# Kernel optimization log

Measured on AMD Instinct MI355X. Metric: run time of the kernel, lower is better.

## Reference

```python
import math
import jax, jax.numpy as jnp
from jax import lax

D_MODEL = 2048
BATCH = 16
SEQ = 256
DEPTH = 4
DEC_BATCH = 8
DEC_SEQ = 2048
PAST_LEN = 512

GRID_W = 64
HEAD_DIM = 128
ATTN_Q_HEADS = 8
ATTN_KV_HEADS = 2
DIFF_HEADS = 4
DIFF_QK_DIM = 64
DIFF_V_DIM = 128
FOURIER_GROUPS = 4
FOURIER_GROUP_DIM = 128
MIX_WIDTH = ATTN_Q_HEADS * HEAD_DIM + DIFF_HEADS * DIFF_V_DIM + FOURIER_GROUPS * FOURIER_GROUP_DIM
D_FF = 4 * D_MODEL
ROPE_THETA = 10000.0
Q_BLOCK = 128
EPS = 1e-6
N_MOD = 6

W_QA = ATTN_Q_HEADS * HEAD_DIM
W_KA = ATTN_KV_HEADS * HEAD_DIM
W_VA = ATTN_KV_HEADS * HEAD_DIM
W_QB = DIFF_HEADS * 2 * DIFF_QK_DIM
W_KB = DIFF_HEADS * 2 * DIFF_QK_DIM
W_VB = DIFF_HEADS * DIFF_V_DIM
W_F = FOURIER_GROUPS * FOURIER_GROUP_DIM
IN_WIDTH = W_QA + W_KA + W_VA + W_QB + W_KB + W_VB + W_F


def rms_norm(x, g):
    xf = x.astype(jnp.float32)
    y = xf * lax.rsqrt(jnp.mean(jnp.square(xf), axis=-1, keepdims=True) + EPS)
    return (y * g.astype(jnp.float32)).astype(x.dtype)


def adaln(cond, w_ada_l, b_ada_l):
    m = jax.nn.silu(cond) @ w_ada_l + b_ada_l
    return jnp.split(m[:, None, :], N_MOD, axis=-1)


def axial_rope_tables(n_tokens, rot_dim):
    rows = n_tokens // GRID_W
    row = jnp.repeat(jnp.arange(rows), GRID_W).astype(jnp.float32)
    col = jnp.tile(jnp.arange(GRID_W), rows).astype(jnp.float32)
    nf = rot_dim // 4
    inv = ROPE_THETA ** (-jnp.arange(nf, dtype=jnp.float32) / nf)
    ang = jnp.concatenate([row[:, None] * inv, col[:, None] * inv], axis=-1)
    return jnp.cos(ang), jnp.sin(ang)


def apply_axial_rope(x, cos, sin):
    half = x.shape[-1] // 2
    nf = half // 2
    shape = (1, cos.shape[0]) + (1,) * (x.ndim - 3) + (half,)
    cos = cos.reshape(shape)
    sin = sin.reshape(shape)
    xf = x.astype(jnp.float32)

    def rot(xh, c, s):
        x1, x2 = xh[..., :nf], xh[..., nf:]
        return jnp.concatenate([x1 * c - x2 * s, x2 * c + x1 * s], axis=-1)

    out_r = rot(xf[..., :half], cos[..., :nf], sin[..., :nf])
    out_c = rot(xf[..., half:], cos[..., nf:], sin[..., nf:])
    return jnp.concatenate([out_r, out_c], axis=-1).astype(x.dtype)


def sweep_query_blocks(fn, q):
    b, t = q.shape[:2]
    nb = t // Q_BLOCK
    qb = jnp.moveaxis(q.reshape((b, nb, Q_BLOCK) + q.shape[2:]), 1, 0)
    ob = jnp.moveaxis(lax.map(fn, qb), 0, 1)
    return ob.reshape((b, t) + ob.shape[3:])


def gqa_attention(q, k, v):
    b, t, hq, d = q.shape
    hkv = k.shape[2]
    g = hq // hkv
    scale = d ** -0.5
    qg = q.reshape(b, t, hkv, g, d)

    def blk(qb):
        s = jnp.einsum('bqhgd,bkhd->bhgqk', qb, k).astype(jnp.float32) * scale
        p = jax.nn.softmax(s, axis=-1)
        return jnp.einsum('bhgqk,bkhd->bqhgd', p.astype(v.dtype), v)

    return sweep_query_blocks(blk, qg).reshape(b, t, hq * d)


def diff_attention(q, k, v, lam):
    scale = q.shape[-1] ** -0.5

    def blk(qb):
        s = jnp.einsum('bqhcd,bkhcd->bhcqk', qb, k).astype(jnp.float32) * scale
        p = jax.nn.softmax(s, axis=-1)
        pd = p[:, :, 0] - lam * p[:, :, 1]
        return jnp.einsum('bhqk,bkhd->bqhd', pd.astype(v.dtype), v)

    return sweep_query_blocks(blk, q)


def fourier_mix(f, w_fourier_l):
    b, t, _ = f.shape
    fg = f.reshape(b, t, FOURIER_GROUPS, FOURIER_GROUP_DIM).astype(jnp.float32)
    spec = jnp.fft.fft2(fg, axes=(1, 3), norm="ortho").real.astype(f.dtype)
    out = jnp.einsum('btgc,gcd->btgd', spec, w_fourier_l)
    return out.reshape(b, t, W_F)


def project(h, w_in_l, qn_a, kn_a, qn_b, kn_b):
    b, t, _ = h.shape
    z = h @ w_in_l
    i0 = W_QA
    i1 = i0 + W_KA
    i2 = i1 + W_VA
    i3 = i2 + W_QB
    i4 = i3 + W_KB
    i5 = i4 + W_VB
    qa = z[..., :i0].reshape(b, t, ATTN_Q_HEADS, HEAD_DIM)
    ka = z[..., i0:i1].reshape(b, t, ATTN_KV_HEADS, HEAD_DIM)
    va = z[..., i1:i2].reshape(b, t, ATTN_KV_HEADS, HEAD_DIM)
    qb = z[..., i2:i3].reshape(b, t, DIFF_HEADS, 2, DIFF_QK_DIM)
    kb = z[..., i3:i4].reshape(b, t, DIFF_HEADS, 2, DIFF_QK_DIM)
    vb = z[..., i4:i5].reshape(b, t, DIFF_HEADS, DIFF_V_DIM)
    f = z[..., i5:]
    return (rms_norm(qa, qn_a), rms_norm(ka, kn_a), va,
            rms_norm(qb, qn_b), rms_norm(kb, kn_b), vb, f)


def trunk_layer(x, cond, lambda_init, ctx, rope, lw):
    (w_ada_l, b_ada_l, norm_mix_g_l, norm_mlp_g_l, w_in_l, q_norm_a_l, k_norm_a_l,
     q_norm_b_l, k_norm_b_l, lambda_q1_l, lambda_k1_l, lambda_q2_l, lambda_k2_l,
     subln_g_l, w_fourier_l, w_out_l, w_mlp_in_l, w_mlp_out_l) = lw
    shift1, scale1, gate1, shift2, scale2, gate2 = adaln(cond, w_ada_l, b_ada_l)

    h = rms_norm(x, norm_mix_g_l) * (1.0 + scale1) + shift1
    qa, ka, va, qb, kb, vb, f = project(h, w_in_l, q_norm_a_l, k_norm_a_l, q_norm_b_l, k_norm_b_l)
    ctx_out = (ka, va, kb, vb)

    if ctx is None:
        keys_a, vals_a, keys_b, vals_b = ka, va, kb, vb
    else:
        (cos_a, sin_a), (cos_b, sin_b) = rope
        qa = apply_axial_rope(qa, cos_a, sin_a)
        qb = apply_axial_rope(qb, cos_b, sin_b)
        keys_a = jnp.concatenate([apply_axial_rope(ka, cos_a, sin_a), ctx[0].astype(ka.dtype)], axis=1)
        vals_a = jnp.concatenate([va, ctx[1].astype(va.dtype)], axis=1)
        keys_b = jnp.concatenate([apply_axial_rope(kb, cos_b, sin_b), ctx[2].astype(kb.dtype)], axis=1)
        vals_b = jnp.concatenate([vb, ctx[3].astype(vb.dtype)], axis=1)

    out_a = gqa_attention(qa, keys_a, vals_a)

    lam = (jnp.exp(jnp.sum(lambda_q1_l.astype(jnp.float32) * lambda_k1_l.astype(jnp.float32)))
           - jnp.exp(jnp.sum(lambda_q2_l.astype(jnp.float32) * lambda_k2_l.astype(jnp.float32)))
           + lambda_init)
    ob = diff_attention(qb, keys_b, vals_b, lam)
    ob = rms_norm(ob, subln_g_l) * (1.0 - lambda_init)
    out_b = ob.reshape(ob.shape[0], ob.shape[1], W_VB)

    out_c = fourier_mix(f, w_fourier_l)

    mix = jnp.concatenate([out_a, out_b, out_c], axis=-1) @ w_out_l
    x = x + gate1 * mix

    h2 = rms_norm(x, norm_mlp_g_l) * (1.0 + scale2) + shift2
    mlp = jnp.square(jax.nn.relu(h2 @ w_mlp_in_l)) @ w_mlp_out_l
    x = x + gate2 * mlp
    return x, ctx_out


def setup_inputs(seed: int = 0) -> dict:
    key = jax.random.key(seed)
    ks = jax.random.split(key, 32)
    f32 = jnp.float32
    nrm = lambda k, shape, s: jax.random.normal(k, shape, f32) * s
    gain = lambda k, shape: 1.0 + 0.02 * jax.random.normal(k, shape, f32)
    return {
        "x_prompt": nrm(ks[0], (BATCH, SEQ, D_MODEL), 1.0),
        "x_sample": nrm(ks[1], (DEC_BATCH, DEC_SEQ, D_MODEL), 1.0),
        "cache_attn_k": nrm(ks[2], (DEC_BATCH, DEPTH, PAST_LEN, ATTN_KV_HEADS, HEAD_DIM), 1.0),
        "cache_attn_v": nrm(ks[3], (DEC_BATCH, DEPTH, PAST_LEN, ATTN_KV_HEADS, HEAD_DIM), 1.0),
        "cache_diff_k": nrm(ks[4], (DEC_BATCH, DEPTH, PAST_LEN, DIFF_HEADS, 2, DIFF_QK_DIM), 1.0),
        "cache_diff_v": nrm(ks[5], (DEC_BATCH, DEPTH, PAST_LEN, DIFF_HEADS, DIFF_V_DIM), 1.0),
        "c": nrm(ks[6], (DEC_BATCH, D_MODEL), 1.0),
        "c_ctx": nrm(ks[7], (D_MODEL,), 1.0),
        "w_ada": nrm(ks[8], (DEPTH, D_MODEL, N_MOD * D_MODEL), D_MODEL ** -0.5),
        "b_ada": nrm(ks[9], (DEPTH, N_MOD * D_MODEL), 0.01),
        "norm_mix_g": gain(ks[10], (DEPTH, D_MODEL)),
        "norm_mlp_g": gain(ks[11], (DEPTH, D_MODEL)),
        "w_in": nrm(ks[12], (DEPTH, D_MODEL, IN_WIDTH), D_MODEL ** -0.5),
        "q_norm_a": gain(ks[13], (DEPTH, HEAD_DIM)),
        "k_norm_a": gain(ks[14], (DEPTH, HEAD_DIM)),
        "q_norm_b": gain(ks[15], (DEPTH, DIFF_QK_DIM)),
        "k_norm_b": gain(ks[16], (DEPTH, DIFF_QK_DIM)),
        "lambda_q1": nrm(ks[17], (DEPTH, DIFF_QK_DIM), 0.1),
        "lambda_k1": nrm(ks[18], (DEPTH, DIFF_QK_DIM), 0.1),
        "lambda_q2": nrm(ks[19], (DEPTH, DIFF_QK_DIM), 0.1),
        "lambda_k2": nrm(ks[20], (DEPTH, DIFF_QK_DIM), 0.1),
        "subln_g": gain(ks[21], (DEPTH, DIFF_V_DIM)),
        "w_fourier": nrm(ks[22], (DEPTH, FOURIER_GROUPS, FOURIER_GROUP_DIM, FOURIER_GROUP_DIM), FOURIER_GROUP_DIM ** -0.5),
        "w_out": nrm(ks[23], (DEPTH, MIX_WIDTH, D_MODEL), MIX_WIDTH ** -0.5),
        "w_mlp_in": nrm(ks[24], (DEPTH, D_MODEL, D_FF), D_MODEL ** -0.5),
        "w_mlp_out": nrm(ks[25], (DEPTH, D_FF, D_MODEL), D_FF ** -0.5),
    }


def reference(x_prompt, x_sample, cache_attn_k, cache_attn_v, cache_diff_k, cache_diff_v, c,
              c_ctx, w_ada, b_ada, norm_mix_g, norm_mlp_g, w_in, q_norm_a, k_norm_a, q_norm_b,
              k_norm_b, lambda_q1, lambda_k1, lambda_q2, lambda_k2, subln_g, w_fourier, w_out,
              w_mlp_in, w_mlp_out):
    n_lat = x_sample.shape[1]
    rope = (axial_rope_tables(n_lat, HEAD_DIM), axial_rope_tables(n_lat, DIFF_QK_DIM))
    cond_ctx = c_ctx[None, :]

    xp = x_prompt
    xs = x_sample
    ka_list, va_list, kb_list, vb_list = [], [], [], []
    for l in range(DEPTH):
        lw = (w_ada[l], b_ada[l], norm_mix_g[l], norm_mlp_g[l], w_in[l], q_norm_a[l], k_norm_a[l],
              q_norm_b[l], k_norm_b[l], lambda_q1[l], lambda_k1[l], lambda_q2[l], lambda_k2[l],
              subln_g[l], w_fourier[l], w_out[l], w_mlp_in[l], w_mlp_out[l])
        lambda_init = 0.8 - 0.6 * math.exp(-0.3 * l)
        xp, (ka, va, kb, vb) = trunk_layer(xp, cond_ctx, lambda_init, None, None, lw)
        ka_list.append(ka)
        va_list.append(va)
        kb_list.append(kb)
        vb_list.append(vb)
        ctx = (cache_attn_k[:, l], cache_attn_v[:, l], cache_diff_k[:, l], cache_diff_v[:, l])
        xs, _ = trunk_layer(xs, c, lambda_init, ctx, rope, lw)

    state_attn_k = jnp.stack(ka_list, axis=1)
    state_attn_v = jnp.stack(va_list, axis=1)
    state_diff_k = jnp.stack(kb_list, axis=1)
    state_diff_v = jnp.stack(vb_list, axis=1)
    return (xp, xs, state_attn_k, state_attn_v, state_diff_k, state_diff_v)
```

## Files before the change

kernel.hip:

```cpp
#include <hip/hip_runtime.h>
#include <stdint.h>
#include <stdio.h>


typedef unsigned short bf16_t;
typedef short bf16x8 __attribute__((ext_vector_type(8)));
typedef float f32x4 __attribute__((ext_vector_type(4)));
typedef float f32x2 __attribute__((ext_vector_type(2)));
typedef unsigned u32x4 __attribute__((ext_vector_type(4)));
typedef unsigned u32x2 __attribute__((ext_vector_type(2)));

constexpr int D = 2048, NB_CTX = 16, T_CTX = 256, NB_LAT = 8, T_LAT = 2048, DEPTH = 4, PAST = 512;
constexpr int M_CTX = NB_CTX * T_CTX;
constexpr int M_LAT = NB_LAT * T_LAT;
constexpr int M_ALL = M_CTX + M_LAT;
constexpr int S_LAT = T_LAT + PAST;
constexpr int N_IN = 4096;
constexpr int N_INRAW = 3584;
constexpr int DFF = 8192;
constexpr int NMOD = 6 * D;
constexpr int NCOND = 9;
constexpr float EPS = 1e-6f;
constexpr size_t OUT_X = 0;
constexpr size_t OUT_SAK = (size_t)M_ALL * D;
constexpr size_t OUT_SAV = OUT_SAK + (size_t)NB_CTX * DEPTH * T_CTX * 256;
constexpr size_t OUT_SDK = OUT_SAV + (size_t)NB_CTX * DEPTH * T_CTX * 256;
constexpr size_t OUT_SDV = OUT_SDK + (size_t)NB_CTX * DEPTH * T_CTX * 512;
constexpr size_t OUT_END = OUT_SDV + (size_t)NB_CTX * DEPTH * T_CTX * 512;

constexpr size_t MiB = (size_t)1 << 20;
constexpr size_t WS_CTL = 0;
constexpr size_t WS_BT_IN = 1 * MiB;
constexpr size_t WS_BT_OUT = 65 * MiB;
constexpr size_t WS_BT_MI = 97 * MiB;
constexpr size_t WS_BT_MO = 225 * MiB;
constexpr size_t WS_DFT_L = 353 * MiB;
// ... 396 lines not shown
        const bf16_t* kal = p.KAL + (size_t)(l * NB_LAT + b) * S_LAT * 256; const bf16_t* val = p.VAL + (size_t)(l * NB_LAT + b) * S_LAT * 256;
        const bf16_t* kbl = p.KBL + (size_t)(l * NB_LAT + b) * S_LAT * 512; const bf16_t* vbl = p.VBL + (size_t)(l * NB_LAT + b) * S_LAT * 512;
        {   ZOff oa{1 << 30, 1, 0, 128}, ob{1 << 30, 4, 0, 128}, oc{1 << 30, 1, 0, (long)T_LAT * S_LAT};
            hipLaunchKernelGGL((k_gemm<true, 0, false>), dim3(S_LAT / 128, T_LAT / 128, 8), dim3(256), 0, st, p.QA + row0 * 1024, 1024L, oa, kal, 256L, ob, (void*)ZF, (long)S_LAT, oc, 128, (const float*)nullptr);
            const long nr = 8L * T_LAT; hipLaunchKernelGGL(k_softmax, dim3((unsigned)(nr / 4)), dim3(256), 0, st, ZF, PB, S_LAT, scA, nr);
            ZOff pa{1 << 30, 1, 0, (long)T_LAT * S_LAT}, pb{1 << 30, 4, 0, 128}, pc{1 << 30, 1, 0, 128};
            hipLaunchKernelGGL((k_gemm<false, 3, false>), dim3(1, T_LAT / 128, 8), dim3(256), 0, st, PB, (long)S_LAT, pa, val, 256L, pb, (void*)(p.MIX + row0 * D), (long)D, pc, S_LAT, (const float*)nullptr); }
        {   ZOff oa{1 << 30, 1, 0, 64}, ob{1 << 30, 1, 0, 64}, oc{1 << 30, 1, 0, (long)T_LAT * S_LAT};
            hipLaunchKernelGGL((k_gemm<true, 0, false>), dim3(S_LAT / 128, T_LAT / 128, 8), dim3(256), 0, st, p.QB + row0 * 512, 512L, oa, kbl, 512L, ob, (void*)ZF, (long)S_LAT, oc, 64, (const float*)nullptr);
            const long nr = 4L * T_LAT; hipLaunchKernelGGL(k_softmax_diff, dim3((unsigned)(nr / 4)), dim3(256), 0, st, ZF, PB, S_LAT, T_LAT, scB, p.LAM + l, nr);
            ZOff pa{1 << 30, 1, 0, (long)T_LAT * S_LAT}, pb{1 << 30, 1, 0, 128}, pc{1 << 30, 1, 0, (long)T_LAT * 128};
            hipLaunchKernelGGL((k_gemm<false, 0, false>), dim3(1, T_LAT / 128, 4), dim3(256), 0, st, PB, (long)S_LAT, pa, vbl, 512L, pb, (void*)p.OTMP, 128L, pc, S_LAT, (const float*)nullptr);
            hipLaunchKernelGGL(k_subln, dim3((unsigned)(nr / 4)), dim3(256), 0, st, p.OTMP, p.MIX, T_LAT, (long)row0, p.subln + l * 128, post, nr); }
        {   hipLaunchKernelGGL((k_gemm<true, 3, true>), dim3(512 / 128, T_LAT / 128, 1), dim3(256), 0, st, p.DFT_L, 4096L, Z0, p.YTL + (size_t)b * 512 * 4096, 4096L, Z0, (void*)(p.MIX + row0 * D + 1536), (long)D, Z0, 4096, (const float*)nullptr); }
    }
    }
    if (mask & 8u) hipLaunchKernelGGL((k_gemm<true, 2, true>), dim3(D / 128, M_ALL / 128, 1), dim3(256), 0, st, p.MIX, (long)D, Z0, p.BT_OUT + (size_t)l * D * D, (long)D, Z0, (void*)p.out, (long)D, Z0, D, mod_l + 2 * D);
    if (mask & 16u) hipLaunchKernelGGL(k_norm, dim3(M_ALL / 4), dim3(256), 0, st, p.x_prompt, p.x_sample, p.out, 0, p.g_mlp + (size_t)l * D, mod_l, 3, p.H);
    if (mask & 32u) hipLaunchKernelGGL((k_gemm<true, 1, true>), dim3(DFF / 128, M_ALL / 128, 1), dim3(256), 0, st, p.H, (long)D, Z0, p.BT_MI + (size_t)l * DFF * D, (long)D, Z0, (void*)p.HID, (long)DFF, Z0, D, (const float*)nullptr);
    if (mask & 64u) hipLaunchKernelGGL((k_gemm<true, 2, true>), dim3(D / 128, M_ALL / 128, 1), dim3(256), 0, st, p.HID, (long)DFF, Z0, p.BT_MO + (size_t)l * D * DFF, (long)DFF, Z0, (void*)p.out, (long)D, Z0, DFF, mod_l + 5 * D);
}
namespace pg8 {
#define PG8_LAS __attribute__((address_space(3)))
typedef unsigned short bf16_t;
typedef short bf16x8 __attribute__((ext_vector_type(8)));
typedef float f32x4 __attribute__((ext_vector_type(4)));
typedef unsigned u32x4 __attribute__((ext_vector_type(4)));
constexpr int BM = 256, BK = 64, HALF = 128, HTB = HALF * BK * 2  , STAGE_BYTES = 8 * HTB, NXCD = 8, WGM = 8;

__host__ __device__ __forceinline__ int lds_byte(int r, int c) { const int st = (r >> 4) * 2 + (c >> 5), rr = r & 15, cc = c & 31, ob = rr * 64 + cc * 2; return st * 1024 + (ob ^ (((ob >> 9) & 1) << 5)); }
__host__ __device__ __forceinline__ void stage_rc(int b, int& R, int& C) { const int st = b / 1024, sb = b % 1024, swz = sb ^ (((sb >> 9) & 1) << 5); R = (st >> 1) * 16 + swz / 64; C = (st & 1) * 32 + (swz % 64) / 2; }
__host__ __device__ __forceinline__ int perm32(int rho) { const int n = rho >> 4, i = rho & 15; return 8 * (i >> 2) + 4 * n + (i & 3); }

struct Unit { int pm, pn; };
struct Gemm { const bf16_t* A; const bf16_t* Bt; int M, N, K; };

struct StaticOrder {
    int nM, nN, nwg, G, c;
    __device__ __forceinline__ const char* aptr(const Unit& u, const Gemm& g) const { return (const char*)g.A + (size_t)u.pm * ((size_t)BM * g.K * 2); }
    __device__ __forceinline__ const char* bptr(const Unit& u, const Gemm& g) const { return (const char*)g.Bt + (size_t)u.pn * ((size_t)BM * g.K * 2); }
    __host__ __device__ void init(int M, int N, int G_, int c_) { nM = M / BM; nN = N / BM; nwg = nM * nN; G = G_; c = c_; }
    __host__ __device__ bool next(int i, Unit& u) const {
        const long L = (long)i * G + c; if (L >= nwg) return false;
        int wgid = (int)L; { const int q = nwg / NXCD, r = nwg % NXCD, xcd = wgid % NXCD, off = wgid / NXCD; wgid = (xcd < r ? xcd * (q + 1) : r * (q + 1) + (xcd - r) * q) + off; }
        const int nig = WGM * nN, gid = wgid / nig, fm = gid * WGM, gsz = (nM - fm) < WGM ? (nM - fm) : WGM;
        u.pm = fm + ((wgid % nig) % gsz); u.pn = (wgid % nig) / gsz; return true;
    }
    __device__ __forceinline__ void a_ready(const Unit&) const {}
    __device__ __forceinline__ void done(const Unit&) const {}
};


__device__ __forceinline__ unsigned cvt_pk_bf16(float lo, float hi) { unsigned r; asm volatile("v_cvt_pk_bf16_f32 %0, %1, %2" : "=v"(r) : "v"(lo), "v"(hi)); return r; }
__device__ __forceinline__ u32x4 pack8(const f32x4 a, const f32x4 b) { u32x4 w; w.x = cvt_pk_bf16(a[0], a[1]); w.y = cvt_pk_bf16(a[2], a[3]); w.z = cvt_pk_bf16(b[0], b[1]); w.w = cvt_pk_bf16(b[2], b[3]); return w; }
#define EPI_LANE_COORDS int t_ = threadIdx.x; asm volatile("" : "+v"(t_)); const int wid_ = __builtin_amdgcn_readfirstlane(t_ >> 6), wr = wid_ >> 2, wc = wid_ & 3, fr = t_ & 15, fq = (t_ >> 4) & 3
struct EpiRelu2 {
    static constexpr bool PERM = false, AFTER_DRAIN = false;
    bf16_t* O; int ldc;
    __device__ __forceinline__ void operator()(const f32x4 (&acc)[2][2][4][2], const Unit& u, int, int, int, int, PG8_LAS unsigned char*) const {
        EPI_LANE_COORDS;
        bf16_t* base = O + (size_t)(u.pm * BM + wr * 64 + fr) * ldc + u.pn * BM + wc * 32 + 8 * fq;
#pragma unroll
        for (int ai = 0; ai < 2; ++ai)
#pragma unroll
            for (int m = 0; m < 4; ++m) { bf16_t* rowp = base + (size_t)(ai * HALF + m * 16) * ldc;
#pragma unroll
                for (int bj = 0; bj < 2; ++bj) { f32x4 v0 = acc[ai][bj][m][0], v1 = acc[ai][bj][m][1];
#pragma unroll
                    for (int e = 0; e < 4; ++e) { const float a = v0[e] > 0.f ? v0[e] : 0.f, b = v1[e] > 0.f ? v1[e] : 0.f; v0[e] = a * a; v1[e] = b * b; }
                    *(u32x4*)(rowp + bj * HALF) = pack8(v0, v1); } }
    }
};
struct EpiBf16Out {
    static constexpr bool PERM = false, AFTER_DRAIN = false;
    bf16_t* O; int ldc; int col_off;
    __device__ __forceinline__ void operator()(const f32x4 (&acc)[2][2][4][2], const Unit& u, int, int, int, int, PG8_LAS unsigned char*) const {
// ... 88 lines not shown
                    asm volatile("" ::: "memory");
                }
            (void)isq;
        } else if (pn == 5 || pn == 10 || pn == 11) {
            const bool isa = pn == 5; const int pitch = isa ? 256 : 512; const int hb = isa ? 0 : 2 * (pn - 10);
            const int sb = wc * 32 + 8 * fq;
#pragma unroll
            for (int ai = 0; ai < 2; ++ai)
#pragma unroll
                for (int m = 0; m < 4; ++m) { const int rl = ai * HALF + m * 16 + rl0; const int tk = tbase + rl; const size_t row = (size_t)pm * BM + rl;
#pragma unroll
                    for (int bj = 0; bj < 2; ++bj) { const int col = (hb + bj) * 128 + sb; const f32x4 x1 = acc[ai][bj][m][0], x2 = acc[ai][bj][m][1];
                        bf16_t* dst;
                        if (lat) dst = (isa ? VAL : VBL) + (lrow + tk) * pitch + col;
                        else { dst = (isa ? VAC : VBC) + row * pitch + col; float* st = out + (isa ? OUT_SAV : OUT_SDV) + ((size_t)(b * DEPTH + l) * T_CTX + tk) * pitch + col; *(f32x4*)st = x1; *(f32x4*)(st + 4) = x2; }
                        *(u32x4*)dst = pack8(x1, x2); } }
        } else {
            const int cs = (pn - 12) >> 1; const int g2 = 2 * ((pn - 12) & 1);
            bf16_t* ybase = lat ? YTL + (size_t)b * 512 * 4096 + cs * T_LAT + tbase : YTC + (size_t)b * 512 * 512 + cs * T_CTX;
            const size_t ypitch = lat ? 4096 : 512;
#pragma unroll
            for (int ai = 0; ai < 2; ++ai)
#pragma unroll
                for (int m = 0; m < 4; ++m) { const int rl = ai * HALF + m * 16 + rl0;
#pragma unroll
                    for (int bj = 0; bj < 2; ++bj)
#pragma unroll
                        for (int n = 0; n < 2; ++n) { const f32x4 v = acc[ai][bj][m][n];
#pragma unroll
                            for (int e = 0; e < 4; ++e) { const int yrow = (g2 + bj) * 128 + wc * 32 + 16 * n + 4 * fq + e; ybase[(size_t)yrow * ypitch + rl] = (bf16_t)(cvt_pk_bf16(v[e], 0.f) & 0xffffu); } } }
        }
    }
};
struct DftOrder {
    int lat, first, count, G, c;
    __device__ __forceinline__ bool next(int i, Unit& u) const {
        const int nu = lat ? 128 : 32; const int k = c - first; if (k < 0 || k >= count) return false; const int id = k + i * count; if (id >= nu) return false;
        if (lat) { const int b = id >> 4, pmm = (id >> 1) & 7; u.pm = 16 + b * 8 + pmm; u.pn = id & 1; } else { u.pm = id >> 1; u.pn = id & 1; }
        return true;
    }
    __device__ __forceinline__ const char* aptr(const Unit& u, const Gemm& g) const { return lat ? (const char*)g.A + (size_t)((u.pm - 16) & 7) * ((size_t)BM * g.K * 2) : (const char*)g.A; }
    __device__ __forceinline__ const char* bptr(const Unit& u, const Gemm& g) const { const int b = lat ? (u.pm - 16) >> 3 : u.pm; return (const char*)g.Bt + ((size_t)b * 512 + (size_t)u.pn * BM) * ((size_t)g.K * 2); }
    __device__ __forceinline__ void a_ready(const Unit&) const {}
    __device__ __forceinline__ void done(const Unit&) const {}
};
template <class Epi, class Sched, bool ALIGN_EPI = false, bool SP2 = false>
__device__ __forceinline__ void gemm_phase(PG8_LAS unsigned char* lds, const Gemm g, const Sched& S, const Epi& E) {
    int tid = threadIdx.x; asm volatile("" : "+v"(tid));
    const int wid = __builtin_amdgcn_readfirstlane(tid >> 6), lane = tid & 63, wr = wid >> 2, wc = wid & 3, fr = lane & 15, fq = lane >> 4;
    const int K = g.K, nt = K / BK;
    unsigned voffA[2], voffB[2];
#pragma unroll
    for (int i = 0; i < 2; ++i) { int R, C; stage_rc(tid * 16 + i * 8192, R, C); const int Rb = Epi::PERM ? ((R & ~31) + perm32(R & 31)) : R;
        voffA[i] = (unsigned)(R * K + C) * 2u; voffB[i] = (unsigned)(Rb * K + C) * 2u; }
    const size_t kstep = (size_t)(BK * 2);
    const size_t hstep = (size_t)HALF * K * 2;
    const size_t tstep = 2 * hstep;
    const unsigned ldsw = (unsigned)wid * 1024u;
    const int aoff = lds_byte(wr * 64 + fr, fq * 8), boff = lds_byte(wc * 32 + fr, fq * 8);
#define PG8_SA(b, h) (((b) * 2 + (h)) * HTB)
#define PG8_SB(b, h) ((4 + (b) * 2 + (h)) * HTB)
#define PG8_STAGE(bufoff, gbase, voff) do { _Pragma("unroll") for (int _i = 0; _i < 2; ++_i) \
        __builtin_amdgcn_global_load_lds((const unsigned*)((const char*)(gbase) + (voff)[_i]), (PG8_LAS unsigned*)(lds + (bufoff) + ldsw + _i * 8192), 16, 0, 0); } while (0)
#define PG8_LDA(dst, b, h) do { _Pragma("unroll") for (int m = 0; m < 4; ++m) _Pragma("unroll") for (int k = 0; k < 2; ++k) dst[m][k] = *(const PG8_LAS bf16x8*)(lds + PG8_SA(b, h) + aoff + m * 2048 + k * 1024); } while (0)
#define PG8_LDB(dst, b, h) do { _Pragma("unroll") for (int n = 0; n < 2; ++n) _Pragma("unroll") for (int k = 0; k < 2; ++k) dst[n][k] = *(const PG8_LAS bf16x8*)(lds + PG8_SB(b, h) + boff + n * 2048 + k * 1024); } while (0)
#define PG8_MMA(ai, bj, At, Bt) do { __builtin_amdgcn_s_setprio(1); _Pragma("unroll") for (int m = 0; m < 4; ++m) _Pragma("unroll") for (int n = 0; n < 2; ++n) _Pragma("unroll") for (int k = 0; k < 2; ++k) \
        acc[ai][bj][m][n] = __builtin_amdgcn_mfma_f32_16x16x32_bf16(Bt[n][k], At[m][k], acc[ai][bj][m][n], 0, 0, 0); __builtin_amdgcn_s_setprio(0); } while (0)
#define PG8_WAIT_V(n) asm volatile("s_waitcnt vmcnt(" #n ")" ::: "memory")
#define PG8_WAIT_L(n) asm volatile("s_waitcnt lgkmcnt(" #n ")" ::: "memory")
#define PG8_BAR __builtin_amdgcn_s_barrier()
#define PG8_SCHED __builtin_amdgcn_sched_barrier(0)
    Unit cur, nxt; int ui = 0;
    if (!S.next(0, cur)) return;
    f32x4 acc[2][2][4][2];
#pragma unroll
    for (int a = 0; a < 2; ++a)
#pragma unroll
        for (int b = 0; b < 2; ++b)
#pragma unroll
            for (int m = 0; m < 4; ++m)
#pragma unroll
                for (int n = 0; n < 2; ++n) acc[a][b][m][n] = (f32x4){0.f, 0.f, 0.f, 0.f};
    bf16x8 At[4][2], B0[2][2], B1[2][2];
// ... 265 lines not shown
    }
    nloc = mine > 0u ? mine : 1u; nx = cnt > 0u ? cnt : 1u;
}

__device__ __forceinline__ void xcd_barrier(const XcdBarrier& b) {
    asm volatile("s_waitcnt vmcnt(0)" ::: "memory");
    __syncthreads();
    if (threadIdx.x == 0) {
        unsigned* bar = b.bar;
        __builtin_amdgcn_s_waitcnt(0);
        unsigned nloc = b.st[0], nx = b.st[1];
        if (nloc == 0u) { xcd_barrier_complete(bar, b.x, nloc, nx); b.st[0] = nloc; b.st[1] = nx; }
        const unsigned old = xb_add(&bar[XB_XSUB(b.x)], 1u);
        const unsigned gen = old / nloc;
        if (old + 1u == (gen + 1u) * nloc) {
            __builtin_amdgcn_fence(__ATOMIC_RELEASE, "agent");
            asm volatile("s_waitcnt vmcnt(0)" ::: "memory");
            const unsigned og = xb_add(&bar[XB_TOP], 1u);
            const unsigned tg = og / nx;
            if (og + 1u == (tg + 1u) * nx) xb_add(&bar[XB_TOPGEN], 1u);
            else XB_SPIN(xb_ld(&bar[XB_TOPGEN]) == tg, bar);
            __builtin_amdgcn_fence(__ATOMIC_ACQUIRE, "agent");
            xb_add(&bar[XB_XGEN(b.x)], 1u);
            asm volatile("s_waitcnt vmcnt(0)" ::: "memory");
        } else {
            XB_SPIN(xb_ld(&bar[XB_XGEN(b.x)]) == gen, bar);
            __builtin_amdgcn_fence(__ATOMIC_ACQUIRE, "agent");
            asm volatile("s_waitcnt vmcnt(0)" ::: "memory");
        }
    }
    __syncthreads();
}

#ifndef PROLOGUE_IN_KERNEL
#define PROLOGUE_IN_KERNEL 1
#endif
#ifndef MIX_PARTS
#define MIX_PARTS 7
#endif
#ifndef PH_MASK
#define PH_MASK 0x7f
#endif
constexpr int NWAVES = 8;
constexpr int RING_BYTES = 131072;
constexpr int PTAB_OFF = RING_BYTES;
constexpr int MISC_OFF = PTAB_OFF + 8192;
constexpr int LDS_BYTES = 147456;
static_assert(pg8::STAGE_BYTES == RING_BYTES && MISC_OFF + 128 <= LDS_BYTES && (int)att::SHM_ATTN <= RING_BYTES, "LDS map");
constexpr int CW_BAR = 4096;
constexpr int N_PHASES = 1 + 7 * DEPTH;

struct MegaArgs { const float* in[26]; float* out; unsigned char* ws; int ph_lo, ph_hi, pad0, pad1; };

__device__ __forceinline__ void attn_a_unit(const Ptrs& P, size_t row0, const bf16_t* Kb, const bf16_t* Vb, int seq, int h, char* lds) {
    att::f32x16 o[4]; float rli[16];
    att::body<128, 1024, 256>(P.QA + row0 * 1024 + h * 128, Kb + (h >> 2) * 128, Vb + (h >> 2) * 128, seq, 0, lds, o, rli);
    int tid = threadIdx.x; asm volatile("" : "+v"(tid));
    const int wid = tid >> 6, lane = tid & 63, r32 = lane & 31, hi = lane >> 5;
    bf16_t* ob = P.MIX + (row0 + wid * 32) * D + h * 128 + r32;
#pragma unroll
    for (int r = 0; r < 16; ++r) { const int orow = att::crow(r, hi);
#pragma unroll
        for (int d0 = 0; d0 < 4; ++d0) ob[(size_t)orow * D + d0 * 32] = (bf16_t)f2bf(o[d0][r] * rli[r]); }
}
__device__ __forceinline__ void attn_b_unit(const Ptrs& P, size_t row0, const bf16_t* Kb, const bf16_t* Vb, int seq, int h, int l, char* lds) {
    float* slot = P.OTMP + (size_t)blockIdx.x * (2 * 256 * 128);
#pragma unroll 1
    for (int c = 0; c < 2; ++c) {
        att::f32x16 o[4]; float rli[16];
        att::body<64, 512, 512>(P.QB + row0 * 512 + h * 128 + c * 64, Kb + h * 128, Vb + h * 128, seq, c * 128, lds, o, rli);
        int tid = threadIdx.x; asm volatile("" : "+v"(tid));
        const int wid = tid >> 6, lane = tid & 63, r32 = lane & 31, hi = lane >> 5;
        float* o1 = slot + (size_t)c * (256 * 128) + (size_t)(wid * 32) * 128 + r32;
#pragma unroll
        for (int r = 0; r < 16; ++r) { const int orow = att::crow(r, hi);
#pragma unroll
            for (int d0 = 0; d0 < 4; ++d0) o1[(size_t)orow * 128 + d0 * 32] = o[d0][r] * rli[r]; }
    }
    asm volatile("s_waitcnt vmcnt(0)" ::: "memory"); __syncthreads();
    {   int tid = threadIdx.x; asm volatile("" : "+v"(tid));
        const int wid = tid >> 6, lane = tid & 63;
        const float lam = P.LAM[l]; const float post = 1.0f - lambda_init_of(l); const float g0 = P.subln[l * 128 + lane], g1 = P.subln[l * 128 + 64 + lane];
#pragma unroll 4
        for (int i = 0; i < 32; ++i) { const int row = wid * 32 + i; const float* a = slot + (size_t)row * 128 + lane; const float* b = a + 256 * 128;
            const float v0 = a[0] - lam * b[0], v1 = a[64] - lam * b[64];
            const float rinv = __builtin_amdgcn_rsqf(wave_sum(v0 * v0 + v1 * v1) * (1.0f / 128.0f) + EPS) * post;
            bf16_t* ob = P.MIX + (row0 + row) * D + 1024 + h * 128 + lane;
            ob[0] = (bf16_t)f2bf(v0 * rinv * g0); ob[64] = (bf16_t)f2bf(v1 * rinv * g1); }
    }
    __syncthreads();
}

__global__ void __launch_bounds__(NWAVES * 64, 2) mega(MegaArgs args) {
    extern __shared__ __attribute__((aligned(16))) unsigned char lds[];
    LAS unsigned char* L = (LAS unsigned char*)lds;
    volatile LAS unsigned* MISC = (volatile LAS unsigned*)(L + MISC_OFF);
    const int G = gridDim.x, bx = blockIdx.x;
    const Ptrs P0 = make_ptrs_hd(args.in, args.out, args.ws);
    gu32* ctl = (gu32*)(args.ws + WS_CTL);
    for (int u = threadIdx.x; u < (LDS_BYTES - MISC_OFF) / 4; u += NWAVES * 64) ((LAS unsigned*)(L + MISC_OFF))[u] = 0u;
    __syncthreads();
    XcdBarrier bar = xcd_barrier_post((unsigned*)(ctl + CW_BAR), MISC + 8);
    const int lo = args.ph_lo, hi = args.ph_hi;
#define IN(k) (lo <= (k) && (k) < hi)
#define PHASE_P int tid = threadIdx.x; asm volatile("" : "+v"(tid)); const int lane = tid & 63, wave = __builtin_amdgcn_readfirstlane(tid >> 6); (void)lane; (void)wave; unsigned char* wsp_ = args.ws; asm volatile("" : "+s"(wsp_)); const Ptrs P = make_ptrs_hd(args.in, args.out, wsp_); const float* mod_l = P.MOD + (size_t)l * NCOND * NMOD; (void)mod_l
#define SEAM(k) do { if (IN(k) && IN((k) + 1)) xcd_barrier(bar); } while (0)
    if (PROLOGUE_IN_KERNEL && IN(0)) {
        const int l = 0; PHASE_P;
        const int t = tid & 255, hf = __builtin_amdgcn_readfirstlane(tid >> 8), hw = bx * 2 + hf, NHW = 2 * G;
        float* sm = (float*)(lds + hf * 40960);
        for (int v0 = 0; v0 < 192; v0 += NHW) { const int vb = v0 + hw; prep_ada_vb(P.c, P.c_ctx, P.w_ada, P.b_ada, P.MOD, vb % 48, vb / 48, t, (float(*)[128])sm, vb < 192); }
#define TR_LOOP(W, K, LDW, WST, BT, BST, MODE, NX, NY) for (int v0 = 0; v0 < (NX) * (NY) * DEPTH; v0 += NHW) { const int vb = v0 + hw; \
            prep_transpose_vb(W, K, LDW, WST, BT, BST, MODE, vb % (NX), (vb / (NX)) % (NY), vb / ((NX) * (NY)), t, (float(*)[129])sm, vb < (NX) * (NY) * DEPTH); }
        TR_LOOP(P.w_in, D, N_INRAW, (size_t)D * N_INRAW, P.BT_IN, (size_t)N_IN * D, 1, D / 32, 3072 / 128)
        TR_LOOP(P.w_out, D, D, (size_t)D * D, P.BT_OUT, (size_t)D * D, 0, D / 32, D / 128)
        TR_LOOP(P.w_mi, D, DFF, (size_t)D * DFF, P.BT_MI, (size_t)DFF * D, 0, D / 32, DFF / 128)
        TR_LOOP(P.w_mo, DFF, D, (size_t)DFF * D, P.BT_MO, (size_t)D * DFF, 0, DFF / 32, D / 128)
#undef TR_LOOP
        {   float* ct = sm; float* st = sm + 128;
            if (t < 128) { float s, c; sincospif((float)t / 64.0f, &s, &c); ct[t] = c; st[t] = s; }
            __syncthreads();
            for (size_t idx = (size_t)hw * 256 + t; idx < (size_t)DEPTH * 4 * 2 * 128 * 128; idx += (size_t)NHW * 256) prep_G_idx(P.w_fourier, P.G, idx, ct, st);
            __syncthreads(); }
        prep_tables_gs(P.ROPE, P.DFT_L, P.DFT_C, P.LAM, P.lq1, P.lk1, P.lq2, P.lk2, (float*)(P.ws + WS_GAIN), P.qn_a, P.kn_a, P.qn_b, P.kn_b, (size_t)bx * 512 + tid, (size_t)G * 512);
        prep_cache_gs(P.cak, P.cav, P.cdk, P.cdv, P.KAL, P.VAL, P.KBL, P.VBL, (size_t)bx * 512 + tid, (size_t)G * 512);
    }
    SEAM(0);
#pragma unroll 1
    for (int l = 0; l < DEPTH; ++l) {
        const int pb = 1 + 7 * l;
        if (((PH_MASK >> 0) & 1) && IN(pb + 0)) { PHASE_P;
            const int gw = bx * NWAVES + wave, NGW = G * NWAVES; const bool first = (l == 0);
            for (int row = gw; row < M_ALL; row += NGW) {
                const float* xrow = first ? (row < M_CTX ? P.x_prompt + (size_t)row * D : P.x_sample + (size_t)(row - M_CTX) * D) : P.out + (size_t)row * D;
                const float* mc = mod_l + (size_t)cond_of_row(row) * NMOD;
                norm_row(xrow, first ? P.out + (size_t)row * D : nullptr, P.g_mix + (size_t)l * D, mc, mc + D, P.H + (size_t)row * D, lane);
            }
            if (PROLOGUE_IN_KERNEL && first) {
                const int t = tid & 255, hf = __builtin_amdgcn_readfirstlane(tid >> 8), hw = bx * 2 + hf, NHW = 2 * G;
                float* sm = (float*)(lds + hf * 40960);
                for (int v0 = 0; v0 < 32 * 4 * DEPTH; v0 += NHW) { const int vb = v0 + hw; prep_fold_vb(P.w_in, P.G, P.BT_IN, vb & 31, (vb >> 5) & 3, vb >> 7, t, (float(*)[132])sm, vb < 32 * 4 * DEPTH); }
            }
        }
        SEAM(pb + 0);
        if (((PH_MASK >> 1) & 1) && IN(pb + 1)) { PHASE_P;
            pg8::Gemm g{P.H, P.BT_IN + (size_t)l * N_IN * D, M_ALL, N_IN, D}; pg8::StaticOrder S; S.init(M_ALL, N_IN, G, bx);
            pg8::EpiIn E{l, P.ws, P.out};
            pg8::gemm_phase<pg8::EpiIn, pg8::StaticOrder, true, true>(L, g, S, E);
        }
        SEAM(pb + 1);
        if (((PH_MASK >> 2) & 1) && IN(pb + 2)) { PHASE_P;
            char* al = (char*)lds;
            if (MIX_PARTS & 1) for (int id = bx; id < 256; id += G) { const int b = id >> 5, h = (id >> 3) & 3, qb = id & 7; const size_t kvrow = (size_t)(l * NB_LAT + b) * S_LAT;
                attn_b_unit(P, (size_t)M_CTX + (size_t)b * T_LAT + qb * 256, P.KBL + kvrow * 512, P.VBL + kvrow * 512, S_LAT, h, l, al); }
            if (MIX_PARTS & 1) for (int id = bx; id < 64; id += G) { const int b = id >> 2, h = id & 3;
                attn_b_unit(P, (size_t)b * T_CTX, P.KBC + (size_t)b * T_CTX * 512, P.VBC + (size_t)b * T_CTX * 512, T_CTX, h, l, al); }
            if (MIX_PARTS & 2) {   pg8::Gemm g{P.DFT_L, P.YTL, T_LAT, 512, 4096}; pg8::DftOrder S{1, 0, 128, G, bx}; pg8::EpiBf16Out E{P.MIX, D, 1536};
                pg8::gemm_phase<pg8::EpiBf16Out, pg8::DftOrder, true, true>(L, g, S, E); }
            if (MIX_PARTS & 2) {   pg8::Gemm g{P.DFT_C, P.YTC, T_CTX, 512, 512}; pg8::DftOrder S{0, 64, 32, G, bx}; pg8::EpiBf16Out E{P.MIX, D, 1536};
                pg8::gemm_phase<pg8::EpiBf16Out, pg8::DftOrder, true, true>(L, g, S, E); }
            if (MIX_PARTS & 4) {   int first, cnt, stride;
                if (G == 256) { if (bx < 128) { first = bx; cnt = 1; stride = 1; } else { first = 128 + 3 * (bx - 128); cnt = 3; stride = 1; } }
                else { first = bx; cnt = (512 - bx + G - 1) / G; stride = G; }
                for (int k = 0; k < cnt; ++k) { const int id = first + k * stride; if (id >= 512) break; const int b = id >> 6, h = (id >> 3) & 7, qb = id & 7; const size_t kvrow = (size_t)(l * NB_LAT + b) * S_LAT;
                    attn_a_unit(P, (size_t)M_CTX + (size_t)b * T_LAT + qb * 256, P.KAL + kvrow * 256, P.VAL + kvrow * 256, S_LAT, h, al); } }
            if (MIX_PARTS & 4) for (int id = bx; id < 128; id += G) { const int b = id >> 3, h = id & 7;
                attn_a_unit(P, (size_t)b * T_CTX, P.KAC + (size_t)b * T_CTX * 256, P.VAC + (size_t)b * T_CTX * 256, T_CTX, h, al); }
        }
        SEAM(pb + 2);
        if (((PH_MASK >> 3) & 1) && IN(pb + 3)) { PHASE_P;
            pg8::Gemm g{P.MIX, P.BT_OUT + (size_t)l * D * D, M_ALL, D, D}; pg8::StaticOrder S; S.init(M_ALL, D, G, bx);
            pg8::EpiRes E{P.out, mod_l + 2 * D};
            pg8::gemm_phase<pg8::EpiRes, pg8::StaticOrder, true, true>(L, g, S, E);
        }
        SEAM(pb + 3);
        if (((PH_MASK >> 4) & 1) && IN(pb + 4)) { PHASE_P;
            const int gw = bx * NWAVES + wave, NGW = G * NWAVES;
            for (int row = gw; row < M_ALL; row += NGW) { const float* mc = mod_l + (size_t)cond_of_row(row) * NMOD;
                norm_row(P.out + (size_t)row * D, nullptr, P.g_mlp + (size_t)l * D, mc + 3 * D, mc + 4 * D, P.H + (size_t)row * D, lane); }
        }
        SEAM(pb + 4);
        if (((PH_MASK >> 5) & 1) && IN(pb + 5)) { PHASE_P;
            pg8::Gemm g{P.H, P.BT_MI + (size_t)l * DFF * D, M_ALL, DFF, D}; pg8::StaticOrder S; S.init(M_ALL, DFF, G, bx);
            pg8::EpiRelu2 E{P.HID, DFF};
            pg8::gemm_phase<pg8::EpiRelu2, pg8::StaticOrder, true, true>(L, g, S, E);
        }
        SEAM(pb + 5);
        if (((PH_MASK >> 6) & 1) && IN(pb + 6)) { PHASE_P;
            pg8::Gemm g{P.HID, P.BT_MO + (size_t)l * D * DFF, M_ALL, D, DFF}; pg8::StaticOrder S; S.init(M_ALL, D, G, bx);
            pg8::EpiRes E{P.out, mod_l + 5 * D};
            pg8::gemm_phase<pg8::EpiRes, pg8::StaticOrder, true, true>(L, g, S, E);
        }
        SEAM(pb + 6);
    }
#undef IN
#undef PHASE_P
#undef SEAM
}
#ifndef FAST_MASK
#define FAST_MASK 0x7f
#endif
#ifndef ONE_LAUNCH
#define ONE_LAUNCH 1
#endif
extern "C" void kernel_launch(void* const* d_in, const int* in_sizes, int n_in, void* d_out, int out_size, void* d_ws, size_t ws_size, hipStream_t stream) {
    if (n_in != 26 || (size_t)out_size != OUT_END || ws_size < WS_END) { fprintf(stderr, "kernel_launch: unexpected shapes (n_in %d out %d ws %zu)\n", n_in, out_size, ws_size); return; }
    static int grid = 0;
    if (grid == 0) {
        int dev = 0, cus = 0;
        if (hipGetDevice(&dev) != hipSuccess || hipDeviceGetAttribute(&cus, hipDeviceAttributeMultiprocessorCount, dev) != hipSuccess) { grid = -1; return; }
        if (hipFuncSetAttribute((const void*)mega, hipFuncAttributeMaxDynamicSharedMemorySize, LDS_BYTES) != hipSuccess) { grid = -1; return; }
        int per_cu = 0; (void)hipOccupancyMaxActiveBlocksPerMultiprocessor(&per_cu, (const void*)mega, NWAVES * 64, LDS_BYTES); (void)hipGetLastError();
        grid = cus;
    }
    if (grid < 0) return;
    const Ptrs p = make_ptrs(d_in, d_out, d_ws);
    (void)hipMemsetAsync((char*)d_ws + WS_CTL, 0, 1 * MiB, stream);
#if !PROLOGUE_IN_KERNEL
    launch_prologue(p, stream);
#endif
    MegaArgs a{}; for (int i = 0; i < 26; ++i) a.in[i] = (const float*)d_in[i]; a.out = (float*)d_out; a.ws = (unsigned char*)d_ws;
#if ONE_LAUNCH
    a.ph_lo = PROLOGUE_IN_KERNEL ? 0 : 1; a.ph_hi = N_PHASES;
    hipLaunchKernelGGL(mega, dim3(grid), dim3(NWAVES * 64), LDS_BYTES, stream, a);
// ... 9 lines not shown
```

Before: 9.908 ms.

## Split-K the tail round of output and MLP-out GEMMs across workgroups

```diff
diff --git a/kernel.hip b/kernel.hip
--- a/kernel.hip
+++ b/kernel.hip
@@ -1,7 +1,6 @@
 #include <hip/hip_runtime.h>
 #include <stdint.h>
 #include <stdio.h>
-
 
 typedef unsigned short bf16_t;
 typedef short bf16x8 __attribute__((ext_vector_type(8)));
@@ -464,16 +463,16 @@
 __host__ __device__ __forceinline__ void stage_rc(int b, int& R, int& C) { const int st = b / 1024, sb = b % 1024, swz = sb ^ (((sb >> 9) & 1) << 5); R = (st >> 1) * 16 + swz / 64; C = (st & 1) * 32 + (swz % 64) / 2; }
 __host__ __device__ __forceinline__ int perm32(int rho) { const int n = rho >> 4, i = rho & 15; return 8 * (i >> 2) + 4 * n + (i & 3); }
 
-struct Unit { int pm, pn; };
-struct Gemm { const bf16_t* A; const bf16_t* Bt; int M, N, K; };
+struct Unit { int pm, pn, kh, aux; };
+struct Gemm { const bf16_t* A; const bf16_t* Bt; int M, N, K, ld; };
 
 struct StaticOrder {
-    int nM, nN, nwg, G, c;
-    __device__ __forceinline__ const char* aptr(const Unit& u, const Gemm& g) const { return (const char*)g.A + (size_t)u.pm * ((size_t)BM * g.K * 2); }
-    __device__ __forceinline__ const char* bptr(const Unit& u, const Gemm& g) const { return (const char*)g.Bt + (size_t)u.pn * ((size_t)BM * g.K * 2); }
+    int nM, nN, nwg, G, c; int rounds = 1 << 30;
+    __device__ __forceinline__ const char* aptr(const Unit& u, const Gemm& g) const { return (const char*)g.A + (size_t)u.pm * ((size_t)BM * g.ld * 2) + (size_t)u.kh * ((size_t)g.K * 2); }
+    __device__ __forceinline__ const char* bptr(const Unit& u, const Gemm& g) const { return (const char*)g.Bt + (size_t)u.pn * ((size_t)BM * g.ld * 2) + (size_t)u.kh * ((size_t)g.K * 2); }
     __host__ __device__ void init(int M, int N, int G_, int c_) { nM = M / BM; nN = N / BM; nwg = nM * nN; G = G_; c = c_; }
     __host__ __device__ bool next(int i, Unit& u) const {
-        const long L = (long)i * G + c; if (L >= nwg) return false;
+        const long L = (long)i * G + c; if (L >= nwg || i >= rounds) return false; u.kh = 0; u.aux = 0;
         int wgid = (int)L; { const int q = nwg / NXCD, r = nwg % NXCD, xcd = wgid % NXCD, off = wgid / NXCD; wgid = (xcd < r ? xcd * (q + 1) : r * (q + 1) + (xcd - r) * q) + off; }
         const int nig = WGM * nN, gid = wgid / nig, fm = gid * WGM, gsz = (nM - fm) < WGM ? (nM - fm) : WGM;
         u.pm = fm + ((wgid % nig) % gsz); u.pn = (wgid % nig) / gsz; return true;
@@ -628,15 +627,75 @@
         }
     }
 };
+struct SplitOrder {
+    StaticOrder base; int c, on;
+    __device__ __forceinline__ void init(int M, int N, int G, int c_) { base.init(M, N, 256, c_ & 127); c = c_; on = (G == 256); }
+    __device__ __forceinline__ bool next(int i, Unit& u) const { if (!on || i > 0) return false; const bool ok = base.next(2, u); u.kh = c >> 7; u.aux = c & 127; return ok; }
+    __device__ __forceinline__ const char* aptr(const Unit& u, const Gemm& g) const { return base.aptr(u, g); }
+    __device__ __forceinline__ const char* bptr(const Unit& u, const Gemm& g) const { return base.bptr(u, g); }
+    __device__ __forceinline__ void a_ready(const Unit&) const {}
+    __device__ __forceinline__ void done(const Unit&) const {}
+};
+struct EpiResSplit {
+    static constexpr bool PERM = false, AFTER_DRAIN = false;
+    float* X; const float* gate; float* part; unsigned* flags; unsigned* tmo;
+    __device__ __forceinline__ void operator()(const f32x4 (&acc)[2][2][4][2], const Unit& u, int, int, int, int, PG8_LAS unsigned char*) const {
+        EPI_LANE_COORDS;
+        float* pb = part + (size_t)u.aux * 65536 + (size_t)t_ * 4;
+        unsigned* flag = flags + (size_t)u.aux * 64;
+        if (u.kh == 1) {
+#pragma unroll
+            for (int ai = 0; ai < 2; ++ai)
+#pragma unroll
+                for (int bj = 0; bj < 2; ++bj)
+#pragma unroll
+                    for (int m = 0; m < 4; ++m)
+#pragma unroll
+                        for (int n = 0; n < 2; ++n) *(f32x4*)(pb + (size_t)(((ai * 2 + bj) * 4 + m) * 2 + n) * 2048) = acc[ai][bj][m][n];
+            asm volatile("s_waitcnt vmcnt(0)" ::: "memory");
+            __builtin_amdgcn_s_barrier(); asm volatile("" ::: "memory");
+            if (t_ == 0) { __builtin_amdgcn_fence(__ATOMIC_RELEASE, "agent"); asm volatile("s_waitcnt vmcnt(0)" ::: "memory");
+                __hip_atomic_store(flag, 1u, __ATOMIC_RELAXED, __HIP_MEMORY_SCOPE_AGENT); }
+        } else {
+            if (wid_ == 0) {
+                unsigned sp = 0;
+                while ((unsigned)__builtin_amdgcn_readfirstlane(__hip_atomic_load(flag, __ATOMIC_RELAXED, __HIP_MEMORY_SCOPE_AGENT)) == 0u) {
+                    __builtin_amdgcn_s_sleep(2);
+                    if ((++sp & 1023u) == 0u) { if (__builtin_amdgcn_readfirstlane(__hip_atomic_load(tmo, __ATOMIC_RELAXED, __HIP_MEMORY_SCOPE_AGENT)) != 0u) break;
+                        if (sp > (1u << 22)) { if (t_ == 0) __hip_atomic_store(tmo, 1u, __ATOMIC_RELAXED, __HIP_MEMORY_SCOPE_AGENT); break; } } }
+                __builtin_amdgcn_fence(__ATOMIC_ACQUIRE, "agent");
+                asm volatile("s_waitcnt vmcnt(0)" ::: "memory");
+            }
+            __builtin_amdgcn_s_barrier(); asm volatile("" ::: "memory");
+            const int cond = u.pm < 16 ? 0 : 1 + ((u.pm - 16) >> 3); const int col0 = u.pn * BM + wc * 32 + 8 * fq;
+            const float* gp = gate + (size_t)cond * NMOD + col0;
+            f32x4 gv[2][2];
+#pragma unroll
+            for (int bj = 0; bj < 2; ++bj) { gv[bj][0] = *(const f32x4*)(gp + bj * HALF); gv[bj][1] = *(const f32x4*)(gp + bj * HALF + 4); }
+            float* base = X + (size_t)(u.pm * BM + wr * 64 + fr) * D + col0;
+#pragma unroll
+            for (int ai = 0; ai < 2; ++ai)
+#pragma unroll
+                for (int m = 0; m < 4; ++m) { float* rowp = base + (size_t)(ai * HALF + m * 16) * D;
+#pragma unroll
+                    for (int bj = 0; bj < 2; ++bj) { f32x4 x0 = *(const f32x4*)(rowp + bj * HALF), x1 = *(const f32x4*)(rowp + bj * HALF + 4);
+                        const f32x4 p0 = *(const f32x4*)(pb + (size_t)(((ai * 2 + bj) * 4 + m) * 2 + 0) * 2048), p1 = *(const f32x4*)(pb + (size_t)(((ai * 2 + bj) * 4 + m) * 2 + 1) * 2048);
+                        x0 = x0 + gv[bj][0] * (acc[ai][bj][m][0] + p0); x1 = x1 + gv[bj][1] * (acc[ai][bj][m][1] + p1);
+                        *(f32x4*)(rowp + bj * HALF) = x0; *(f32x4*)(rowp + bj * HALF + 4) = x1; }
+                    asm volatile("" ::: "memory"); }
+        }
+    }
+};
 struct DftOrder {
     int lat, first, count, G, c;
     __device__ __forceinline__ bool next(int i, Unit& u) const {
         const int nu = lat ? 128 : 32; const int k = c - first; if (k < 0 || k >= count) return false; const int id = k + i * count; if (id >= nu) return false;
+        u.kh = 0; u.aux = 0;
         if (lat) { const int b = id >> 4, pmm = (id >> 1) & 7; u.pm = 16 + b * 8 + pmm; u.pn = id & 1; } else { u.pm = id >> 1; u.pn = id & 1; }
         return true;
     }
-    __device__ __forceinline__ const char* aptr(const Unit& u, const Gemm& g) const { return lat ? (const char*)g.A + (size_t)((u.pm - 16) & 7) * ((size_t)BM * g.K * 2) : (const char*)g.A; }
-    __device__ __forceinline__ const char* bptr(const Unit& u, const Gemm& g) const { const int b = lat ? (u.pm - 16) >> 3 : u.pm; return (const char*)g.Bt + ((size_t)b * 512 + (size_t)u.pn * BM) * ((size_t)g.K * 2); }
+    __device__ __forceinline__ const char* aptr(const Unit& u, const Gemm& g) const { return lat ? (const char*)g.A + (size_t)((u.pm - 16) & 7) * ((size_t)BM * g.ld * 2) : (const char*)g.A; }
+    __device__ __forceinline__ const char* bptr(const Unit& u, const Gemm& g) const { const int b = lat ? (u.pm - 16) >> 3 : u.pm; return (const char*)g.Bt + ((size_t)b * 512 + (size_t)u.pn * BM) * ((size_t)g.ld * 2); }
     __device__ __forceinline__ void a_ready(const Unit&) const {}
     __device__ __forceinline__ void done(const Unit&) const {}
 };
@@ -644,7 +703,7 @@
 __device__ __forceinline__ void gemm_phase(PG8_LAS unsigned char* lds, const Gemm g, const Sched& S, const Epi& E) {
     int tid = threadIdx.x; asm volatile("" : "+v"(tid));
     const int wid = __builtin_amdgcn_readfirstlane(tid >> 6), lane = tid & 63, wr = wid >> 2, wc = wid & 3, fr = lane & 15, fq = lane >> 4;
-    const int K = g.K, nt = K / BK;
+    const int K = g.ld, nt = g.K / BK;
     unsigned voffA[2], voffB[2];
 #pragma unroll
     for (int i = 0; i < 2; ++i) { int R, C; stage_rc(tid * 16 + i * 8192, R, C); const int Rb = Epi::PERM ? ((R & ~31) + perm32(R & 31)) : R;
@@ -976,6 +1035,9 @@
     __syncthreads();
 }
 
+#ifndef DUP_MASK
+#define DUP_MASK 0
+#endif
 #ifndef PROLOGUE_IN_KERNEL
 #define PROLOGUE_IN_KERNEL 1
 #endif
@@ -991,6 +1053,8 @@
 constexpr int MISC_OFF = PTAB_OFF + 8192;
 constexpr int LDS_BYTES = 147456;
 static_assert(pg8::STAGE_BYTES == RING_BYTES && MISC_OFF + 128 <= LDS_BYTES && (int)att::SHM_ATTN <= RING_BYTES, "LDS map");
+constexpr int CW_TMO = 64;
+constexpr int CW_FLAG = 16384;
 constexpr int CW_BAR = 4096;
 constexpr int N_PHASES = 1 + 7 * DEPTH;
 
@@ -1049,7 +1113,7 @@
 #define IN(k) (lo <= (k) && (k) < hi)
 #define PHASE_P int tid = threadIdx.x; asm volatile("" : "+v"(tid)); const int lane = tid & 63, wave = __builtin_amdgcn_readfirstlane(tid >> 6); (void)lane; (void)wave; unsigned char* wsp_ = args.ws; asm volatile("" : "+s"(wsp_)); const Ptrs P = make_ptrs_hd(args.in, args.out, wsp_); const float* mod_l = P.MOD + (size_t)l * NCOND * NMOD; (void)mod_l
 #define SEAM(k) do { if (IN(k) && IN((k) + 1)) xcd_barrier(bar); } while (0)
-    if (PROLOGUE_IN_KERNEL && IN(0)) {
+    _Pragma("unroll 1") for (int rep_ = 0; rep_ < 1 + ((DUP_MASK >> 7) & 1); ++rep_) if (PROLOGUE_IN_KERNEL && IN(0)) {
         const int l = 0; PHASE_P;
         const int t = tid & 255, hf = __builtin_amdgcn_readfirstlane(tid >> 8), hw = bx * 2 + hf, NHW = 2 * G;
         float* sm = (float*)(lds + hf * 40960);
@@ -1073,7 +1137,7 @@
 #pragma unroll 1
     for (int l = 0; l < DEPTH; ++l) {
         const int pb = 1 + 7 * l;
-        if (((PH_MASK >> 0) & 1) && IN(pb + 0)) { PHASE_P;
+        _Pragma("unroll 1") for (int rep_ = 0; rep_ < 1 + ((DUP_MASK >> 0) & 1); ++rep_) if (((PH_MASK >> 0) & 1) && IN(pb + 0)) { PHASE_P;
             const int gw = bx * NWAVES + wave, NGW = G * NWAVES; const bool first = (l == 0);
             for (int row = gw; row < M_ALL; row += NGW) {
                 const float* xrow = first ? (row < M_CTX ? P.x_prompt + (size_t)row * D : P.x_sample + (size_t)(row - M_CTX) * D) : P.out + (size_t)row * D;
@@ -1087,21 +1151,21 @@
             }
         }
         SEAM(pb + 0);
-        if (((PH_MASK >> 1) & 1) && IN(pb + 1)) { PHASE_P;
-            pg8::Gemm g{P.H, P.BT_IN + (size_t)l * N_IN * D, M_ALL, N_IN, D}; pg8::StaticOrder S; S.init(M_ALL, N_IN, G, bx);
+        _Pragma("unroll 1") for (int rep_ = 0; rep_ < 1 + ((DUP_MASK >> 1) & 1); ++rep_) if (((PH_MASK >> 1) & 1) && IN(pb + 1)) { PHASE_P;
+            pg8::Gemm g{P.H, P.BT_IN + (size_t)l * N_IN * D, M_ALL, N_IN, D, D}; pg8::StaticOrder S; S.init(M_ALL, N_IN, G, bx);
             pg8::EpiIn E{l, P.ws, P.out};
             pg8::gemm_phase<pg8::EpiIn, pg8::StaticOrder, true, true>(L, g, S, E);
         }
         SEAM(pb + 1);
-        if (((PH_MASK >> 2) & 1) && IN(pb + 2)) { PHASE_P;
+        _Pragma("unroll 1") for (int rep_ = 0; rep_ < 1 + ((DUP_MASK >> 2) & 1); ++rep_) if (((PH_MASK >> 2) & 1) && IN(pb + 2)) { PHASE_P;
             char* al = (char*)lds;
             if (MIX_PARTS & 1) for (int id = bx; id < 256; id += G) { const int b = id >> 5, h = (id >> 3) & 3, qb = id & 7; const size_t kvrow = (size_t)(l * NB_LAT + b) * S_LAT;
                 attn_b_unit(P, (size_t)M_CTX + (size_t)b * T_LAT + qb * 256, P.KBL + kvrow * 512, P.VBL + kvrow * 512, S_LAT, h, l, al); }
             if (MIX_PARTS & 1) for (int id = bx; id < 64; id += G) { const int b = id >> 2, h = id & 3;
                 attn_b_unit(P, (size_t)b * T_CTX, P.KBC + (size_t)b * T_CTX * 512, P.VBC + (size_t)b * T_CTX * 512, T_CTX, h, l, al); }
-            if (MIX_PARTS & 2) {   pg8::Gemm g{P.DFT_L, P.YTL, T_LAT, 512, 4096}; pg8::DftOrder S{1, 0, 128, G, bx}; pg8::EpiBf16Out E{P.MIX, D, 1536};
+            if (MIX_PARTS & 2) {   pg8::Gemm g{P.DFT_L, P.YTL, T_LAT, 512, 4096, 4096}; pg8::DftOrder S{1, 0, 128, G, bx}; pg8::EpiBf16Out E{P.MIX, D, 1536};
                 pg8::gemm_phase<pg8::EpiBf16Out, pg8::DftOrder, true, true>(L, g, S, E); }
-            if (MIX_PARTS & 2) {   pg8::Gemm g{P.DFT_C, P.YTC, T_CTX, 512, 512}; pg8::DftOrder S{0, 64, 32, G, bx}; pg8::EpiBf16Out E{P.MIX, D, 1536};
+            if (MIX_PARTS & 2) {   pg8::Gemm g{P.DFT_C, P.YTC, T_CTX, 512, 512, 512}; pg8::DftOrder S{0, 64, 32, G, bx}; pg8::EpiBf16Out E{P.MIX, D, 1536};
                 pg8::gemm_phase<pg8::EpiBf16Out, pg8::DftOrder, true, true>(L, g, S, E); }
             if (MIX_PARTS & 4) {   int first, cnt, stride;
                 if (G == 256) { if (bx < 128) { first = bx; cnt = 1; stride = 1; } else { first = 128 + 3 * (bx - 128); cnt = 3; stride = 1; } }
@@ -1113,27 +1177,33 @@
         }
         SEAM(pb + 2);
         if (((PH_MASK >> 3) & 1) && IN(pb + 3)) { PHASE_P;
-            pg8::Gemm g{P.MIX, P.BT_OUT + (size_t)l * D * D, M_ALL, D, D}; pg8::StaticOrder S; S.init(M_ALL, D, G, bx);
+            pg8::Gemm g{P.MIX, P.BT_OUT + (size_t)l * D * D, M_ALL, D, D, D}; pg8::StaticOrder S; S.init(M_ALL, D, G, bx); if (G == 256) S.rounds = 2;
             pg8::EpiRes E{P.out, mod_l + 2 * D};
             pg8::gemm_phase<pg8::EpiRes, pg8::StaticOrder, true, true>(L, g, S, E);
+            {   pg8::Gemm g2{P.MIX, P.BT_OUT + (size_t)l * D * D, M_ALL, D, D / 2, D}; pg8::SplitOrder S2; S2.init(M_ALL, D, G, bx);
+                pg8::EpiResSplit E2{P.out, mod_l + 2 * D, P.OTMP, (unsigned*)(ctl + CW_FLAG) + (size_t)(l * 2 + 0) * 128 * 64, (unsigned*)(ctl + CW_TMO)};
+                pg8::gemm_phase<pg8::EpiResSplit, pg8::SplitOrder, true, true>(L, g2, S2, E2); }
         }
         SEAM(pb + 3);
-        if (((PH_MASK >> 4) & 1) && IN(pb + 4)) { PHASE_P;
+        _Pragma("unroll 1") for (int rep_ = 0; rep_ < 1 + ((DUP_MASK >> 4) & 1); ++rep_) if (((PH_MASK >> 4) & 1) && IN(pb + 4)) { PHASE_P;
             const int gw = bx * NWAVES + wave, NGW = G * NWAVES;
             for (int row = gw; row < M_ALL; row += NGW) { const float* mc = mod_l + (size_t)cond_of_row(row) * NMOD;
                 norm_row(P.out + (size_t)row * D, nullptr, P.g_mlp + (size_t)l * D, mc + 3 * D, mc + 4 * D, P.H + (size_t)row * D, lane); }
         }
         SEAM(pb + 4);
-        if (((PH_MASK >> 5) & 1) && IN(pb + 5)) { PHASE_P;
-            pg8::Gemm g{P.H, P.BT_MI + (size_t)l * DFF * D, M_ALL, DFF, D}; pg8::StaticOrder S; S.init(M_ALL, DFF, G, bx);
+        _Pragma("unroll 1") for (int rep_ = 0; rep_ < 1 + ((DUP_MASK >> 5) & 1); ++rep_) if (((PH_MASK >> 5) & 1) && IN(pb + 5)) { PHASE_P;
+            pg8::Gemm g{P.H, P.BT_MI + (size_t)l * DFF * D, M_ALL, DFF, D, D}; pg8::StaticOrder S; S.init(M_ALL, DFF, G, bx);
             pg8::EpiRelu2 E{P.HID, DFF};
             pg8::gemm_phase<pg8::EpiRelu2, pg8::StaticOrder, true, true>(L, g, S, E);
         }
         SEAM(pb + 5);
         if (((PH_MASK >> 6) & 1) && IN(pb + 6)) { PHASE_P;
-            pg8::Gemm g{P.HID, P.BT_MO + (size_t)l * D * DFF, M_ALL, D, DFF}; pg8::StaticOrder S; S.init(M_ALL, D, G, bx);
+            pg8::Gemm g{P.HID, P.BT_MO + (size_t)l * D * DFF, M_ALL, D, DFF, DFF}; pg8::StaticOrder S; S.init(M_ALL, D, G, bx); if (G == 256) S.rounds = 2;
             pg8::EpiRes E{P.out, mod_l + 5 * D};
             pg8::gemm_phase<pg8::EpiRes, pg8::StaticOrder, true, true>(L, g, S, E);
+            {   pg8::Gemm g2{P.HID, P.BT_MO + (size_t)l * D * DFF, M_ALL, D, DFF / 2, DFF}; pg8::SplitOrder S2; S2.init(M_ALL, D, G, bx);
+                pg8::EpiResSplit E2{P.out, mod_l + 5 * D, P.OTMP, (unsigned*)(ctl + CW_FLAG) + (size_t)(l * 2 + 1) * 128 * 64, (unsigned*)(ctl + CW_TMO)};
+                pg8::gemm_phase<pg8::EpiResSplit, pg8::SplitOrder, true, true>(L, g2, S2, E2); }
         }
         SEAM(pb + 6);
     }
```

Measured after the change: 9.780 ms. No clear change (-1.3%).
